# Performance work log

Measured on AMD Instinct MI355X. Metric: run time of the kernel, lower is better.

The kernel has to match this reference:

```python
"""Bidirectional hybrid encoder layer (Hymba-style parallel head groups).

Each layer: one RMSNorm feeds one combined input projection whose columns are
partitioned between two head groups: (A) differential attention with a shared
T5 relative-position bias, and (B) a bidirectional Griffin RG-LRU block (centred
width-4 depthwise conv, forward + backward RG-LRU scans with separate gate/decay
parameters, GeLU output gate). Group outputs are concatenated and passed through
one output projection and a residual add, followed by a pre-normed SwiGLU FFN
with its own residual add. A final RMSNorm closes the trunk.

Inputs:  x (BATCH, SEQ, D_MODEL) float32 plus parameters (see setup_inputs).
Output:  (BATCH, SEQ, D_MODEL).
"""
import math
import jax, jax.numpy as jnp
from jax import lax

D_MODEL = 1024
BATCH = 8
SEQ = 4096
DEPTH = 1

D_ATTN = D_MODEL // 2
D_LRU = D_MODEL - D_ATTN
DIFF_HEAD_DIM = 64
N_DIFF_HEADS = D_ATTN // (2 * DIFF_HEAD_DIM)
DIFF_V_DIM = 2 * DIFF_HEAD_DIM
Q_BLOCK = 128
NUM_BUCKETS = 32
MAX_DISTANCE = 128
LRU_BLOCKS = 8
LRU_BLOCK_DIM = D_LRU // LRU_BLOCKS
CONV_WIDTH = 4
LRU_C = 8.0
D_FF = int(math.ceil(D_MODEL * 8 / 3 / 256) * 256)
D_IN = 3 * D_ATTN + 2 * D_LRU
NORM_EPS = 1e-6


def rms_norm(x, g):
    xf = x.astype(jnp.float32)
    y = xf * lax.rsqrt(jnp.mean(xf * xf, axis=-1, keepdims=True) + NORM_EPS)
    return (y * g.astype(jnp.float32)).astype(x.dtype)


def t5_bucket(rel):
    """Bidirectional T5 bucket of relative distance rel = key_pos - query_pos."""
    half = NUM_BUCKETS // 2
    ret = jnp.where(rel > 0, half, 0)
    n = jnp.abs(rel)
    max_exact = half // 2
    nf = jnp.maximum(n, 1).astype(jnp.float32)
    large = max_exact + (jnp.log(nf / max_exact) / math.log(MAX_DISTANCE / max_exact)
                         * (half - max_exact)).astype(jnp.int32)
    large = jnp.minimum(large, half - 1)
    return ret + jnp.where(n < max_exact, n, large)


def diff_attention(q, k, v, lam, rel_bias, subln_g, lambda_init):
    """q,k: (B,S,D_ATTN) -> heads (H,2,d); v: (B,S,D_ATTN) -> (H,2d). Returns (B,S,D_ATTN)."""
    B, S, _ = q.shape
    H, Dh, Dv = N_DIFF_HEADS, DIFF_HEAD_DIM, DIFF_V_DIM
    nb = S // Q_BLOCK
    q = q.reshape(B, S, H, 2, Dh)
    k = k.reshape(B, S, H, 2, Dh)
    v = v.reshape(B, S, H, Dv).transpose(0, 2, 1, 3)
    k1 = k[:, :, :, 0].transpose(0, 2, 1, 3)
    k2 = k[:, :, :, 1].transpose(0, 2, 1, 3)
    q1b = q[:, :, :, 0].transpose(0, 2, 1, 3).reshape(B, H, nb, Q_BLOCK, Dh).transpose(2, 0, 1, 3, 4)
    q2b = q[:, :, :, 1].transpose(0, 2, 1, 3).reshape(B, H, nb, Q_BLOCK, Dh).transpose(2, 0, 1, 3, 4)
    starts = jnp.arange(nb, dtype=jnp.int32) * Q_BLOCK
    key_pos = jnp.arange(S, dtype=jnp.int32)
    scale = 1.0 / math.sqrt(Dh)
    table = rel_bias.astype(jnp.float32)

    def one_block(args):
        q1_blk, q2_blk, start = args
        q_pos = start + jnp.arange(Q_BLOCK, dtype=jnp.int32)
        bucket = t5_bucket(key_pos[None, :] - q_pos[:, None])
        bias = table[bucket].transpose(2, 0, 1)[None]
        s1 = jnp.einsum('bhqd,bhkd->bhqk', q1_blk, k1).astype(jnp.float32) * scale + bias
        s2 = jnp.einsum('bhqd,bhkd->bhqk', q2_blk, k2).astype(jnp.float32) * scale + bias
        attn = jax.nn.softmax(s1, axis=-1) - lam * jax.nn.softmax(s2, axis=-1)
        return jnp.einsum('bhqk,bhkd->bhqd', attn.astype(v.dtype), v)

    o = lax.map(one_block, (q1b, q2b, starts))
    o = o.transpose(1, 0, 3, 2, 4).reshape(B, S, H, Dv)
    o = rms_norm(o, subln_g) * (1.0 - lambda_init)
    return o.reshape(B, S, H * Dv)


def block_diag_linear(x, w, b):
    """x: (B,S,D_LRU); w: (LRU_BLOCKS, bd, bd); b: (D_LRU,)."""
    B, S, _ = x.shape
    xb = x.reshape(B, S, LRU_BLOCKS, LRU_BLOCK_DIM)
    return jnp.einsum('bsnd,nde->bsne', xb, w).reshape(B, S, D_LRU) + b


def centred_depthwise_conv(x, w, b):
    """Width-4 centred depthwise conv over positions (offsets -2..+1). w: (4, D_LRU)."""
    S = x.shape[1]
    xp = jnp.pad(x, ((0, 0), (CONV_WIDTH // 2, CONV_WIDTH - 1 - CONV_WIDTH // 2), (0, 0)))
    out = sum(xp[:, t:t + S] * w[t] for t in range(CONV_WIDTH))
    return out + b


def rglru_direction(xc, w_r, b_r, w_i, b_i, lam, reverse):
    """One RG-LRU scan over positions. xc: (B,S,D_LRU) float32."""
    r = jax.nn.sigmoid(block_diag_linear(xc, w_r, b_r))
    i = jax.nn.sigmoid(block_diag_linear(xc, w_i, b_i))
    log_a = -LRU_C * r * jax.nn.softplus(-lam)
    a = jnp.exp(log_a)
    u = jnp.sqrt(-jnp.expm1(2.0 * log_a)) * (i * xc)

    def combine(left, right):
        a1, b1 = left
        a2, b2 = right
        return a1 * a2, a2 * b1 + b2

    _, h = lax.associative_scan(combine, (a, u), reverse=reverse, axis=1)
    return h


def bidirectional_rglru_group(xr, gr, conv_w, conv_b, w_rg, b_rg, w_ig, b_ig, lru_lambda):
    xf = xr.astype(jnp.float32)
    xc = centred_depthwise_conv(xf, conv_w.astype(jnp.float32), conv_b.astype(jnp.float32))
    h_fwd = rglru_direction(xc, w_rg[0].astype(jnp.float32), b_rg[0].astype(jnp.float32),
                            w_ig[0].astype(jnp.float32), b_ig[0].astype(jnp.float32),
                            lru_lambda[0].astype(jnp.float32), reverse=False)
    h_bwd = rglru_direction(xc, w_rg[1].astype(jnp.float32), b_rg[1].astype(jnp.float32),
                            w_ig[1].astype(jnp.float32), b_ig[1].astype(jnp.float32),
                            lru_lambda[1].astype(jnp.float32), reverse=True)
    y = jax.nn.gelu(gr.astype(jnp.float32)) * (h_fwd + h_bwd)
    return y.astype(xr.dtype)


def setup_inputs(seed: int = 0) -> dict:
    key = jax.random.key(seed)
    ks = jax.random.split(key, 24)
    f32 = jnp.float32

    def nrm(k, shape, scale):
        return jax.random.normal(k, shape, f32) * scale

    def gain(k, shape):
        return 1.0 + 0.05 * jax.random.normal(k, shape, f32)

    u = jax.random.uniform(ks[13], (DEPTH, 2, D_LRU), f32, 0.9, 0.999)
    a0 = u ** (1.0 / LRU_C)
    lru_lambda = jnp.log(a0) - jnp.log1p(-a0)
    return {
        "x": jax.random.normal(ks[0], (BATCH, SEQ, D_MODEL), f32),
        "attn_norm_g": gain(ks[1], (DEPTH, D_MODEL)),
        "w_in": nrm(ks[2], (DEPTH, D_MODEL, D_IN), D_MODEL ** -0.5),
        "lambda_q1": nrm(ks[3], (DEPTH, DIFF_HEAD_DIM), 0.1),
        "lambda_k1": nrm(ks[4], (DEPTH, DIFF_HEAD_DIM), 0.1),
        "lambda_q2": nrm(ks[5], (DEPTH, DIFF_HEAD_DIM), 0.1),
        "lambda_k2": nrm(ks[6], (DEPTH, DIFF_HEAD_DIM), 0.1),
        "subln_g": gain(ks[7], (DEPTH, DIFF_V_DIM)),
        "rel_bias": nrm(ks[8], (NUM_BUCKETS, N_DIFF_HEADS), 0.5),
        "conv_w": nrm(ks[9], (DEPTH, CONV_WIDTH, D_LRU), CONV_WIDTH ** -0.5),
        "conv_b": nrm(ks[10], (DEPTH, D_LRU), 0.01),
        "w_rg": nrm(ks[11], (DEPTH, 2, LRU_BLOCKS, LRU_BLOCK_DIM, LRU_BLOCK_DIM), LRU_BLOCK_DIM ** -0.5),
        "b_rg": nrm(ks[12], (DEPTH, 2, D_LRU), 0.01),
        "w_ig": nrm(ks[14], (DEPTH, 2, LRU_BLOCKS, LRU_BLOCK_DIM, LRU_BLOCK_DIM), LRU_BLOCK_DIM ** -0.5),
        "b_ig": nrm(ks[15], (DEPTH, 2, D_LRU), 0.01),
        "lru_lambda": lru_lambda,
        "w_out": nrm(ks[16], (DEPTH, D_MODEL, D_MODEL), D_MODEL ** -0.5),
        "ffn_norm_g": gain(ks[17], (DEPTH, D_MODEL)),
        "w_gate": nrm(ks[18], (DEPTH, D_MODEL, D_FF), D_MODEL ** -0.5),
        "w_up": nrm(ks[19], (DEPTH, D_MODEL, D_FF), D_MODEL ** -0.5),
        "w_down": nrm(ks[20], (DEPTH, D_FF, D_MODEL), D_FF ** -0.5),
        "final_norm_g": gain(ks[21], (D_MODEL,)),
    }


def reference(x, attn_norm_g, w_in, lambda_q1, lambda_k1, lambda_q2, lambda_k2, subln_g,
              rel_bias, conv_w, conv_b, w_rg, b_rg, w_ig, b_ig, lru_lambda, w_out,
              ffn_norm_g, w_gate, w_up, w_down, final_norm_g):
    h = x
    for l in range(DEPTH):
        lambda_init = 0.8 - 0.6 * math.exp(-0.3 * l)
        n = rms_norm(h, attn_norm_g[l])
        proj = jnp.einsum('bsd,de->bse', n, w_in[l])
        q, k, v, xr, gr = jnp.split(
            proj, [D_ATTN, 2 * D_ATTN, 3 * D_ATTN, 3 * D_ATTN + D_LRU], axis=-1)
        lam = (jnp.exp(jnp.sum(lambda_q1[l].astype(jnp.float32) * lambda_k1[l].astype(jnp.float32)))
               - jnp.exp(jnp.sum(lambda_q2[l].astype(jnp.float32) * lambda_k2[l].astype(jnp.float32)))
               + lambda_init)
        y_attn = diff_attention(q, k, v, lam, rel_bias, subln_g[l], lambda_init)
        y_lru = bidirectional_rglru_group(xr, gr, conv_w[l], conv_b[l], w_rg[l], b_rg[l],
                                          w_ig[l], b_ig[l], lru_lambda[l])
        mixed = jnp.concatenate([y_attn, y_lru], axis=-1)
        h = h + jnp.einsum('bse,ed->bsd', mixed, w_out[l])
        n2 = rms_norm(h, ffn_norm_g[l])
        g = jnp.einsum('bsd,df->bsf', n2, w_gate[l])
        up = jnp.einsum('bsd,df->bsf', n2, w_up[l])
        h = h + jnp.einsum('bsf,fd->bsd', jax.nn.silu(g) * up, w_down[l])
    return rms_norm(h, final_norm_g)
```

## Files before the change

kernel.hip:

```cpp
#include <hip/hip_runtime.h>
#include <hip/hip_cooperative_groups.h>
#include <cstdio>
#include <cstdint>
#include <cmath>
#define STAGE 4
namespace pg8 {
#define PG8_LAS __attribute__((address_space(3)))
typedef unsigned short bf16_t;
typedef short bf16x8 __attribute__((ext_vector_type(8)));
typedef float f32x4 __attribute__((ext_vector_type(4)));
typedef unsigned u32x4 __attribute__((ext_vector_type(4)));
constexpr int BM = 256, BK = 64, HALF = 128, HTB = HALF * BK * 2  , STAGE_BYTES = 8 * HTB, NXCD = 8, WGM = 8;

__host__ __device__ __forceinline__ int lds_byte(int r, int c) { const int st = (r >> 4) * 2 + (c >> 5), rr = r & 15, cc = c & 31, ob = rr * 64 + cc * 2; return st * 1024 + (ob ^ (((ob >> 9) & 1) << 5)); }
__host__ __device__ __forceinline__ void stage_rc(int b, int& R, int& C) { const int st = b / 1024, sb = b % 1024, swz = sb ^ (((sb >> 9) & 1) << 5); R = (st >> 1) * 16 + swz / 64; C = (st & 1) * 32 + (swz % 64) / 2; }
__host__ __device__ __forceinline__ int perm32(int rho) { const int n = rho >> 4, i = rho & 15; return 8 * (i >> 2) + 4 * n + (i & 3); }

struct Unit { int pm, pn; };
struct Gemm { const bf16_t* A; const bf16_t* Bt; int M, N, K; };

struct StaticOrder {
    int nM, nN, nwg, G, c;
    __host__ __device__ void init(int M, int N, int G_, int c_) { nM = M / BM; nN = N / BM; nwg = nM * nN; G = G_; c = c_; }
    __host__ __device__ bool next(int i, Unit& u) const {
// ... 408 lines not shown
#pragma unroll
    for (int q = 0; q < NR; ++q) { const float rstd = 1.0f / sqrtf(s[q] * (1.f / D) + EPS); u32x2* o8 = (u32x2*)(orow + (size_t)q * D) + lane;
#pragma unroll
        for (int j = 0; j < 4; ++j) { u32x2 w; w.x = cvt_pk_bf16(v[q][j][0] * rstd * gg[j][0], v[q][j][1] * rstd * gg[j][1]); w.y = cvt_pk_bf16(v[q][j][2] * rstd * gg[j][2], v[q][j][3] * rstd * gg[j][3]); o8[64 * j] = w; } }
}

namespace att {
constexpr int NT = S / 64, SLOT = 16384, LDS_K = 0, LDS_V = 3 * SLOT, LDS_OST = 4 * SLOT, LDS_X = 0;
constexpr int LDS_WSF = LDS_MISC, LDS_BIAS = LDS_MISC + 2048, LDS_TOT = LDS_MISC + 3072, LDS_CW = LDS_MISC + 5120;
constexpr int THR = 8;
typedef LAS const char* lds_cptr;
typedef short v4i16_t __attribute__((ext_vector_type(4)));
__device__ __forceinline__ int crow(int r, int hi) { return (r & 3) + 8 * (r >> 2) + 4 * hi; }
__device__ __forceinline__ void glds16(const void* gsrc, unsigned lds_dst) { unsigned keep;
    asm volatile("s_mov_b32 %0, m0\n\ts_mov_b32 m0, %2\n\ts_nop 0\n\tglobal_load_lds_dwordx4 %1, off\n\ts_mov_b32 m0, %0" : "=&s"(keep) : "v"(gsrc), "s"(lds_dst) : "memory"); }
__device__ __forceinline__ s16x4 vtr(lds_cptr p) { return __builtin_bit_cast(s16x4, __builtin_amdgcn_ds_read_tr16_b64_v4i16((LAS v4i16_t*)p)); }
#define ATT_MX3(a, b, c) __builtin_fmaxf(__builtin_fmaxf((a), (b)), (c))
__device__ __forceinline__ float rowmax(const f32x16& p0, const f32x16& p1) {
    float a = ATT_MX3(p0[0], p0[1], p1[0]), b = ATT_MX3(p0[2], p0[3], p1[1]); a = ATT_MX3(a, p1[2], p1[3]);
#pragma unroll
    for (int r = 4; r < 16; r += 4) { a = ATT_MX3(a, p0[r], p0[r + 1]); b = ATT_MX3(b, p0[r + 2], p0[r + 3]); a = ATT_MX3(a, p1[r], p1[r + 1]); b = ATT_MX3(b, p1[r + 2], p1[r + 3]); }
    float m = __builtin_fmaxf(a, b); auto rr = __builtin_amdgcn_permlane32_swap(__float_as_uint(m), __float_as_uint(m), false, false);
    return __builtin_fmaxf(__uint_as_float(rr[0]), __uint_as_float(rr[1]));
}
#define ATT_WAIT_BAR(N) asm volatile("s_waitcnt vmcnt(" #N ") lgkmcnt(0)\n\ts_barrier" ::: "memory")
#define ATT_MFMA(a, b, c) __builtin_amdgcn_mfma_f32_32x32x16_bf16(a, b, c, 0, 0, 0)

template <bool FIRST>
__device__ __forceinline__ void tile_h1(int t, lds_cptr kp, const bf16x8 (&qr)[4], f32x16 (&o)[4], u32x4 (&pw)[4], float& mhat, float& l_reg,
                                        LAS float* wsf, const LAS float* btab, int qrow, int qw0, float c_left, float c_right, int r32, int hi) {
    const int relmin = 64 * t - qw0 - 31, relmax = 64 * t + 63 - qw0;
    const bool band = !(relmax <= -91 || relmin >= 91);
    const float cb = band ? 0.f : (relmin >= 91 ? c_right : c_left);
    f32x16 p0, p1;
    const f32x16 z16 = (f32x16){0.f, 0.f, 0.f, 0.f, 0.f, 0.f, 0.f, 0.f, 0.f, 0.f, 0.f, 0.f, 0.f, 0.f, 0.f, 0.f};
#pragma unroll
    for (int d0 = 0; d0 < 4; ++d0) {
        const bf16x8 k0 = *(const LAS bf16x8*)(kp + d0 * 2048), k1 = *(const LAS bf16x8*)(kp + d0 * 2048 + 512);
        if (d0 == 0) { p0 = ATT_MFMA(k0, qr[0], z16); p1 = ATT_MFMA(k1, qr[0], z16); }
        else { p0 = ATT_MFMA(k0, qr[d0], p0); p1 = ATT_MFMA(k1, qr[d0], p1); }
    }
    if (band) {
        const int relb = 64 * t + 4 * hi - qrow + 128;
#pragma unroll
        for (int r = 0; r < 16; ++r) { const int i0 = relb + (r & 3) + 8 * (r >> 2); const int a0 = i0 < 0 ? 0 : (i0 > 255 ? 255 : i0); const int i1 = i0 + 32; const int a1 = i1 < 0 ? 0 : (i1 > 255 ? 255 : i1);
            p0[r] += btab[a0]; p1[r] += btab[a1]; }
    }
    const float rm = rowmax(p0, p1) + cb;
    if (FIRST) { mhat = rm; }
    else if (__builtin_expect(__any(rm - mhat > (float)THR), 0)) {
        const float dl = __builtin_fmaxf(rm - mhat, 0.f); mhat += dl;
        const float f = __builtin_amdgcn_exp2f(-dl); l_reg *= f;
        if (hi == 0) wsf[r32] = f;
        asm volatile("s_waitcnt lgkmcnt(0)" ::: "memory");
        float fr[16];
#pragma unroll
        for (int r = 0; r < 16; ++r) fr[r] = wsf[crow(r, hi)];
#pragma unroll
        for (int db = 0; db < 4; ++db)
#pragma unroll
            for (int r = 0; r < 16; ++r) o[db][r] *= fr[r];
        asm volatile("s_waitcnt lgkmcnt(0)" ::: "memory");
    }
    const float off = cb - mhat;
    float sacc = 0.f;
#pragma unroll
    for (int r = 0; r < 16; ++r) { p0[r] = __builtin_amdgcn_exp2f(p0[r] + off); p1[r] = __builtin_amdgcn_exp2f(p1[r] + off); sacc += p0[r] + p1[r]; }
    l_reg += sacc;
#pragma unroll
    for (int ks = 0; ks < 4; ++ks) { const f32x16& P = (ks < 2) ? p0 : p1; const int b = 8 * (ks & 1);
        pw[ks] = (u32x4){cvt_pk_bf16(P[b], P[b + 1]), cvt_pk_bf16(P[b + 2], P[b + 3]), cvt_pk_bf16(P[b + 4], P[b + 5]), cvt_pk_bf16(P[b + 6], P[b + 7])}; }
}
__device__ __forceinline__ void tile_h2(lds_cptr vp, f32x16 (&o)[4], const u32x4 (&pw)[4]) {
#pragma unroll
    for (int ks = 0; ks < 4; ++ks)
#pragma unroll
        for (int db = 0; db < 4; ++db) {
            const s16x4 lo = vtr(vp + db * 4096 + ks * 1024), h4 = vtr(vp + db * 4096 + ks * 1024 + 512);
            const bf16x8 vf = (bf16x8){lo[0], lo[1], lo[2], lo[3], h4[0], h4[1], h4[2], h4[3]};
            o[db] = ATT_MFMA(__builtin_bit_cast(bf16x8, pw[ks]), vf, o[db]);
        }
}

__device__ __forceinline__ void attn_unit(int b, int h, int qb, const bf16_t* Q, const bf16_t* KT, const bf16_t* VT, bf16_t* MIXED, LAS unsigned char* lds, float lam, const float* subln_g, const float* rel_bias) {
    const int tid = threadIdx.x, lane = tid & 63, r32 = lane & 31, hi = lane >> 5; const int wid = __builtin_amdgcn_readfirstlane(tid >> 6);
    const int wq = wid & 3, mp = wid >> 2;
    const size_t rowbase = (size_t)b * S; const int q0 = qb * 128, qw0 = q0 + 32 * wq, qrow = qw0 + r32;
    LAS float* btab = (LAS float*)(lds + LDS_BIAS); LAS float* wsf = (LAS float*)(lds + LDS_WSF) + wid * 64;
    if (tid < 256) { const int rel = tid - 128; const int n = rel < 0 ? -rel : rel; int bk; if (n < 8) bk = n; else { bk = 2 + (31 - __clz(n * n)); if (bk > 15) bk = 15; } if (rel > 0) bk += 16;
        btab[tid] = rel_bias[bk * NH + h] * LOG2E; }
    const float c_left = rel_bias[15 * NH + h] * LOG2E, c_right = rel_bias[31 * NH + h] * LOG2E;
    const bf16_t* Qw = Q + (rowbase + qw0) * 512 + h * 128 + mp * 64;
    bf16x8 qr[4];
#pragma unroll
    for (int d0 = 0; d0 < 4; ++d0) qr[d0] = *(const bf16x8*)(Qw + (size_t)r32 * 512 + d0 * 16 + hi * 8);
    const char* k1src = (const char*)KT + ((size_t)((b * 4 + h) * 2) * 64) * 8192 + wid * 1024 + lane * 16;
    const char* k2src = k1src + (size_t)64 * 8192;
    const char* vsrc = (const char*)VT + ((size_t)(b * 4 + h) * 64) * 16384 + wid * 1024 + lane * 16;
    const unsigned lds0 = (unsigned)(uintptr_t)(unsigned char*)lds;
    const unsigned kdst = lds0 + LDS_K + wid * 1024, vdst = lds0 + LDS_V + wid * 1024;
    const lds_cptr kp0 = (lds_cptr)lds + LDS_K + mp * 8192 + hi * 1024 + r32 * 16;
    const lds_cptr vp0 = (lds_cptr)lds + LDS_V + ((lane >> 4) & 1) * 32 + (lane & 3) * 8 + (4 * hi + ((lane & 15) >> 2)) * 64;
#define ATT_DMA_TILE(t, ks_, vs_) do { glds16(k1src + (size_t)(t) * 8192, (unsigned)__builtin_amdgcn_readfirstlane(kdst + (ks_))); glds16(k2src + (size_t)(t) * 8192, (unsigned)__builtin_amdgcn_readfirstlane(kdst + (ks_) + 8192)); \
        glds16(vsrc + (size_t)(t) * 16384, (unsigned)__builtin_amdgcn_readfirstlane(vdst + (vs_))); glds16(vsrc + (size_t)(t) * 16384 + 8192, (unsigned)__builtin_amdgcn_readfirstlane(vdst + (vs_) + 8192)); } while (0)
    ATT_DMA_TILE(0, 0, 0); ATT_DMA_TILE(1, SLOT, SLOT);
    float mhat = 0.f, l_reg = 0.f; f32x16 o[4]; u32x4 pw[4];
#pragma unroll
    for (int db = 0; db < 4; ++db)
#pragma unroll
        for (int r = 0; r < 16; ++r) o[db][r] = 0.f;
    int ksl = 0, ksl2 = 2 * SLOT, vsl = 0, vsl2 = 2 * SLOT, vprev = 0;
#define ATT_ROT() do { ksl = (ksl == 2 * SLOT) ? 0 : ksl + SLOT; ksl2 = (ksl2 == 2 * SLOT) ? 0 : ksl2 + SLOT; vprev = vsl; vsl = (vsl + SLOT) & (4 * SLOT - 1); vsl2 = (vsl2 + SLOT) & (4 * SLOT - 1); } while (0)
#define ATT_H1(FIRST_, t) tile_h1<FIRST_>(t, kp0 + ksl, qr, o, pw, mhat, l_reg, wsf, btab, qrow, qw0, c_left, c_right, r32, hi)
    if (mp == 0) {
        ATT_WAIT_BAR(4); ATT_DMA_TILE(2, ksl2, vsl2); ATT_H1(true, 0); tile_h2(vp0 + vsl, o, pw); ATT_ROT();
        for (int t = 1; t < NT - 2; ++t) { ATT_WAIT_BAR(4); ATT_DMA_TILE(t + 2, ksl2, vsl2); ATT_H1(false, t); tile_h2(vp0 + vsl, o, pw); ATT_ROT(); }
        ATT_WAIT_BAR(4); ATT_H1(false, NT - 2); tile_h2(vp0 + vsl, o, pw); ATT_ROT();
        ATT_WAIT_BAR(0); ATT_H1(false, NT - 1); tile_h2(vp0 + vsl, o, pw);
    } else {
        ATT_WAIT_BAR(4); ATT_DMA_TILE(2, ksl2, vsl2); ATT_H1(true, 0); ATT_ROT();
        for (int t = 1; t < NT - 2; ++t) { ATT_WAIT_BAR(4); ATT_DMA_TILE(t + 2, ksl2, vsl2); tile_h2(vp0 + vprev, o, pw); ATT_H1(false, t); ATT_ROT(); }
        ATT_WAIT_BAR(4); tile_h2(vp0 + vprev, o, pw); ATT_H1(false, NT - 2); ATT_ROT();
        ATT_WAIT_BAR(0); tile_h2(vp0 + vprev, o, pw); ATT_H1(false, NT - 1);
        tile_h2(vp0 + vsl, o, pw);
    }
#undef ATT_H1
    { auto rr = __builtin_amdgcn_permlane32_swap(__float_as_uint(l_reg), __float_as_uint(l_reg), false, false); l_reg = __uint_as_float(rr[0]) + __uint_as_float(rr[1]); }
    const float scale_q = (mp == 0 ? 1.0f : lam) * __builtin_amdgcn_rcpf(l_reg);
    if (hi == 0) wsf[r32] = scale_q;
    asm volatile("s_waitcnt lgkmcnt(0)" ::: "memory");
    float sc[16];
#pragma unroll
    for (int r = 0; r < 16; ++r) sc[r] = wsf[crow(r, hi)];
    asm volatile("s_waitcnt lgkmcnt(0)\n\ts_barrier" ::: "memory");
    LAS float* X = (LAS float*)(lds + LDS_X) + wq * 4096 + lane;
    if (mp == 1) {
#pragma unroll
        for (int db = 0; db < 4; ++db)
#pragma unroll
            for (int r = 0; r < 16; ++r) X[(db * 16 + r) * 64] = o[db][r] * sc[r];
    }
    asm volatile("s_waitcnt lgkmcnt(0)\n\ts_barrier" ::: "memory");
    if (mp == 0) {
        float ss[16];
#pragma unroll
        for (int r = 0; r < 16; ++r) ss[r] = 0.f;
#pragma unroll
        for (int db = 0; db < 4; ++db)
#pragma unroll
            for (int r = 0; r < 16; ++r) { const float d = o[db][r] * sc[r] - X[(db * 16 + r) * 64]; o[db][r] = d; ss[r] += d * d; }
#pragma unroll
        for (int r = 0; r < 16; ++r) {
#pragma unroll
            for (int x = 1; x < 32; x <<= 1) ss[r] += __shfl_xor(ss[r], x);
            ss[r] = __builtin_amdgcn_rsqf(ss[r] * (1.0f / 128.0f) + EPS) * 0.8f;
        }
        LAS bf16_t* stg = (LAS bf16_t*)(lds + LDS_OST) + wq * 4096;
#pragma unroll
        for (int db = 0; db < 4; ++db) { const float g = subln_g[db * 32 + r32];
#pragma unroll
            for (int r = 0; r < 16; ++r) { const unsigned w = cvt_pk_bf16(o[db][r] * ss[r] * g, 0.f); stg[crow(r, hi) * 128 + db * 32 + r32] = (bf16_t)(w & 0xffffu); } }
        asm volatile("s_waitcnt lgkmcnt(0)" ::: "memory");
        bf16_t* Ow = MIXED + (rowbase + qw0) * 1024 + h * 128;
#pragma unroll
        for (int i = 0; i < 8; ++i) { const int row = i * 4 + (lane >> 4), ch = lane & 15; const u32x4 v = *(const LAS u32x4*)(stg + row * 128 + ch * 8); *(u32x4*)(Ow + (size_t)row * 1024 + ch * 8) = v; }
    }
    asm volatile("s_waitcnt vmcnt(0) lgkmcnt(0)\n\ts_barrier" ::: "memory");
#undef ATT_DMA_TILE
#undef ATT_ROT
}
}

namespace lru {
template <int N> __device__ __forceinline__ float dpp_shr(float v, float ident) {
    return __int_as_float(__builtin_amdgcn_update_dpp(__float_as_int(ident), __float_as_int(v), 0x110 + N, 0xF, 0xF, false));
}
#define LRU_MFMA16(a, b, c) __builtin_amdgcn_mfma_f32_16x16x32_bf16(a, b, c, 0, 0, 0)
__device__ __forceinline__ void lru_rows(bf16x8 (&rowv)[2][7], __amdgpu_buffer_rsrc_t xsrd, int dir, int Pb, int ch0) {
#pragma unroll
    for (int k = 0; k < 7; ++k) {
        const int tt = dir ? (S - Pb - k) : (Pb - 2 + k);
#pragma unroll
        for (int ks = 0; ks < 2; ++ks) rowv[ks][k] = __builtin_bit_cast(bf16x8, __builtin_amdgcn_raw_buffer_load_b128(xsrd, (tt * 512 + ch0 + 32 * ks) * 2, 0, 0));
    }
}
__device__ __forceinline__ void lru_item(int b, int cg, const bf16_t* XR, const bf16_t* GR, float* HF, bf16_t* MIXED, LAS unsigned char* lds,
                                         const float* conv_w, const float* conv_b, const float* w_rg, const float* b_rg, const float* w_ig, const float* b_ig, const float* lru_lambda) {
    const int tid = threadIdx.x, lane = tid & 63, p = lane & 15, g = lane >> 4; const int wid = __builtin_amdgcn_readfirstlane(tid >> 6);
    const int n = cg >> 2, e16 = cg & 3, c0 = n * 64 + e16 * 16;
    const size_t rowbase = (size_t)b * S;
    const __amdgpu_buffer_rsrc_t XRb = __builtin_amdgcn_make_buffer_rsrc((void*)(XR + rowbase * 512), (short)0, S * 512 * 2, 0x00020000); const int ch0 = n * 64 + 8 * g;
    LAS float* tot = (LAS float*)(lds + att::LDS_TOT);
    bf16x8 idf;
#pragma unroll
    for (int j = 0; j < 8; ++j) idf[j] = ((8 * g + j) == (16 * (e16 & 1) + p)) ? (short)0x3f80 : (short)0;
    int par = 0;
    LAS float* cwl = (LAS float*)(lds + att::LDS_CW);
    if (tid < 320) { const int j = tid >> 6, c = tid & 63; cwl[tid] = (j < 4) ? conv_w[j * 512 + n * 64 + c] : conv_b[n * 64 + c]; }
    __syncthreads();
    for (int dir = 0; dir < 2; ++dir) {
        bf16x8 wrf[2], wif[2];
#pragma unroll
        for (int ks = 0; ks < 2; ++ks) {
            unsigned wr_[4], wi_[4];
#pragma unroll
            for (int j2 = 0; j2 < 4; ++j2) { const int d = 32 * ks + 8 * g + 2 * j2; const size_t i0 = ((size_t)((dir * 8 + n) * 64 + d)) * 64 + e16 * 16 + p;
                wr_[j2] = cvt_pk_bf16(w_rg[i0], w_rg[i0 + 64]); wi_[j2] = cvt_pk_bf16(w_ig[i0], w_ig[i0 + 64]); }
            wrf[ks] = __builtin_bit_cast(bf16x8, (u32x4){wr_[0], wr_[1], wr_[2], wr_[3]}); wif[ks] = __builtin_bit_cast(bf16x8, (u32x4){wi_[0], wi_[1], wi_[2], wi_[3]});
        }
// ... 119 lines not shown
struct Args { const float* in[22]; float* out; unsigned char* ws; int ph_lo, ph_hi; };
constexpr int N_PHASES = 6;

__global__ void __launch_bounds__(NWAVES * 64, 2) mk_fwd(Args args) {
    extern __shared__ __attribute__((aligned(16))) unsigned char lds_raw[];
    LAS unsigned char* lds = (LAS unsigned char*)lds_raw;
    const int tid = threadIdx.x, lane = tid & 63; const int wave = __builtin_amdgcn_readfirstlane(tid >> 6);
    const int G = gridDim.x, bx = blockIdx.x; const int vcu = (G % 8 == 0) ? (bx % 8) * (G / 8) + bx / 8 : bx;
    unsigned char* ws = args.ws;
    const float* x = args.in[0]; float* out = args.out;
    bf16_t* WIN = (bf16_t*)(ws + WS_WIN); bf16_t* WOUT = (bf16_t*)(ws + WS_WOUT); bf16_t* WGU = (bf16_t*)(ws + WS_WGU); bf16_t* WDN = (bf16_t*)(ws + WS_WDN);
    float* RSS1 = (float*)(ws + WS_RSS1); float* RSS2 = (float*)(ws + WS_RSS2);
    bf16_t* XN = (bf16_t*)(ws + WS_XN); bf16_t* HB = XN;
    bf16_t* Qb = (bf16_t*)(ws + WS_Q); bf16_t* KT = (bf16_t*)(ws + WS_KT); bf16_t* VT = (bf16_t*)(ws + WS_VT); bf16_t* XR = (bf16_t*)(ws + WS_XR); bf16_t* GR = (bf16_t*)(ws + WS_GR);
    float* HF = (float*)(ws + WS_HF); bf16_t* MIXED = (bf16_t*)(ws + WS_MIXED); bf16_t* ACT = (bf16_t*)(ws + WS_ACT);
    const int lo = args.ph_lo, hi = args.ph_hi;
    volatile LAS unsigned* bst = (volatile LAS unsigned*)(lds + LDS_MISC + 8192);
    if (tid == 0) { bst[0] = 0u; bst[1] = 0u; }
    __syncthreads();
    xb::XcdBarrier bar = xb::xcd_barrier_post((unsigned*)ws, bst);
    if (lo > 1000) cooperative_groups::this_grid().sync();
#define IN(k) (lo <= (k) && (k) < hi)
#ifndef REP_PHASE
#define REP_PHASE -1
#endif
#define REPS(k) ((REP_PHASE == (k)) ? 2 : 1)
#define REPSYNC(k, rep) do { if ((rep) + 1 < REPS(k)) xb::xcd_barrier(bar); } while (0)
#define SEAM(k) do { if (IN(k) && IN((k) + 1)) { xb::xcd_barrier(bar); } } while (0)

    if (IN(0)) for (int rep = 0; rep < REPS(0); ++rep) {
        LAS float* scr = (LAS float*)(lds + wave * 16384);
        const int gw = vcu * NWAVES + wave, NGW = G * NWAVES;
        constexpr int I_IN = (D / 64) * (DIN / 32), I_OUT = (D / 64) * (D / 32), I_G = (D / 64) * (DFF / 32), I_DN = (DFF / 64) * (D / 32);
        constexpr int NITEMS = I_IN + I_OUT + 2 * I_G + I_DN;
        for (int it = gw; it < NITEMS; it += NGW) {
            int r = it;
            if (r < I_IN) { p0_transpose_item<0>(args.in[2], D, DIN, WIN, nullptr, scr, r, lane); continue; } r -= I_IN;
            if (r < I_OUT) { p0_transpose_item<0>(args.in[16], D, D, WOUT, nullptr, scr, r, lane); continue; } r -= I_OUT;
            if (r < I_G) { p0_transpose_item<1>(args.in[18], D, DFF, WGU, args.in[17], scr, r, lane); continue; } r -= I_G;
            if (r < I_G) { p0_transpose_item<2>(args.in[19], D, DFF, WGU, args.in[17], scr, r, lane); continue; } r -= I_G;
            p0_transpose_item<0>(args.in[20], DFF, D, WDN, nullptr, scr, r, lane);
        }
        for (int m = gw * 4; m < M; m += NGW * 4) rms_rows_to_bf16<4>(x + (size_t)m * D, args.in[1], XN + (size_t)m * D, lane);
        REPSYNC(0, rep);
    }
    SEAM(0);
    if (IN(1)) for (int rep = 0; rep < REPS(1); ++rep) {
        pg8::Gemm g{XN, WIN, M, DIN, D}; pg8::StaticOrder So; So.init(M, DIN, G, bx);
        pg8::EpiInProj E{Qb, KT, VT, XR, GR, QSCALE};
        pg8::gemm_phase<pg8::EpiInProj, pg8::StaticOrder, true, true>(lds, g, So, E);
        REPSYNC(1, rep);
    }
    SEAM(1);
    if (IN(2)) {
        float lam;
        { float s1 = 0.f, s2 = 0.f; for (int i = 0; i < 64; ++i) { s1 += args.in[3][i] * args.in[4][i]; s2 += args.in[5][i] * args.in[6][i]; } lam = expf(s1) - expf(s2) + 0.2f; }
        for (int rep = 0; rep < REPS(20); ++rep)
        for (int rnd = 0; rnd * G + vcu < NB * NH * 32; ++rnd) {
            const int u = rnd * G + vcu; int b_, h_, qb_;
            if (G == 256) { b_ = vcu >> 5; h_ = rnd; qb_ = vcu & 31; } else { qb_ = u & 31; h_ = (u >> 5) & 3; b_ = u >> 7; }
            att::attn_unit(b_, h_, qb_, Qb, KT, VT, MIXED, lds, lam, args.in[7], args.in[8]);
        }
        for (int rep = 0; rep < REPS(21); ++rep)
        for (int it = vcu; it < NB * 32; it += G) {
            const int b_ = it >> 5, cg = it & 31;
            lru::lru_item(b_, cg, XR, GR, HF, MIXED, lds, args.in[9], args.in[10], args.in[11], args.in[12], args.in[13], args.in[14], args.in[15]);
        }
    }
    SEAM(2);
    if (IN(3)) for (int rep = 0; rep < REPS(3); ++rep) {
        pg8::Gemm g{MIXED, WOUT, M, D, D}; pg8::StaticOrder So; So.init(M, D, G, bx);
        pg8::EpiResid<true, false> E{x, out, HB, RSS1, D};
        pg8::gemm_phase<pg8::EpiResid<true, false>, pg8::StaticOrder, true, true>(lds, g, So, E);
        REPSYNC(3, rep);
    }
    SEAM(3);
    if (IN(4)) for (int rep = 0; rep < REPS(4); ++rep) {
        pg8::Gemm g{HB, WGU, M, 2 * DFF, D}; pg8::StaticOrder So; So.init(M, 2 * DFF, G, bx);
        pg8::EpiGateUp E{ACT, RSS1, DFF, EPS};
        pg8::gemm_phase<pg8::EpiGateUp, pg8::StaticOrder, true, true>(lds, g, So, E);
        REPSYNC(4, rep);
    }
    SEAM(4);
    if (IN(5)) {
        if (G == 256) {
#pragma unroll 1
            for (int half = 0; half < 2; ++half) {
                const size_t r0 = (size_t)half * (M / 2);
                pg8::Gemm g{ACT + r0 * DFF, WDN, M / 2, D, DFF}; pg8::StaticOrder So; So.init(M / 2, D, G, bx);
                pg8::EpiDownNorm E{HB + r0 * D, out + r0 * D, args.in[21], RSS2 + r0 * 4, (unsigned*)ws + 4096 + 64 * 64 * half, D, EPS};
                pg8::gemm_phase<pg8::EpiDownNorm, pg8::StaticOrder, false, true>(lds, g, So, E);
                __syncthreads();
            }
        }
    }
#if REP_PHASE == 99
    for (int i = 0; i < 20; ++i) xb::xcd_barrier(bar);
#endif
#undef IN
#undef SEAM
}
}
namespace dbg {
using namespace mk;
__global__ void __launch_bounds__(256) k_unpack_proj(const bf16_t* Qb, const bf16_t* KT, const bf16_t* VT, const bf16_t* XR, const bf16_t* GR, float* q, float* k, float* v, float* xr, float* gr) {
    const size_t idx = (size_t)blockIdx.x * 256 + threadIdx.x;
    const int c = (int)(idx & 511); const int row = (int)(idx >> 9); const int b = row >> 12, tok = row & 4095, t = tok >> 6, rr = tok & 63;
    q[idx] = bf2f(Qb[idx]) * (1.0f / QSCALE);
    { const int h = c >> 7, w = c & 127, s = w >> 6, d = w & 63, chunk = d >> 3, j = d & 7;
      k[idx] = bf2f(KT[((((size_t)(b * 4 + h) * 2 + s) * 64 + t) * 8 + chunk) * 512 + rr * 8 + j]); }
    { const int h = c >> 7, dv = c & 127, db = dv >> 5, cc = dv & 31;
      v[idx] = bf2f(VT[(((size_t)(b * 4 + h) * 64 + t) * 4 + db) * 2048 + rr * 32 + cc]); }
    xr[idx] = bf2f(XR[idx]); gr[idx] = bf2f(GR[idx]);
}
__global__ void __launch_bounds__(256) k_unpack_bf16(const bf16_t* src, float* dst) { const size_t idx = (size_t)blockIdx.x * 256 + threadIdx.x; dst[idx] = bf2f(src[idx]); }
}

#ifndef STAGE
#define STAGE 4
#endif
static void mk_launch_phases(const mk::Args& a0, int lo, int hi, int grid, hipStream_t stream, bool coop) {
    mk::Args a = a0; a.ph_lo = lo; a.ph_hi = hi;
    if (coop) { void* args[] = {&a}; hipError_t e = hipLaunchCooperativeKernel((const void*)mk::mk_fwd, dim3(grid), dim3(mk::NWAVES * 64), args, mk::LDS_BYTES, stream);
        if (e != hipSuccess) fprintf(stderr, "cooperative launch failed: %s (grid %d)\n", hipGetErrorString(e), grid); }
    else { hipLaunchKernelGGL(mk::mk_fwd, dim3(grid), dim3(mk::NWAVES * 64), mk::LDS_BYTES, stream, a); }
}

extern "C" void kernel_launch(void* const* d_in, const int* in_sizes, int n_in, void* d_out, int out_size, void* d_ws, size_t ws_size, hipStream_t stream) {
    static int grid = 0;
    if (grid == 0) {
        int dev = 0, cus = 0, per_cu = 0;
        hipGetDevice(&dev); hipDeviceGetAttribute(&cus, hipDeviceAttributeMultiprocessorCount, dev);
        if (hipFuncSetAttribute((const void*)mk::mk_fwd, hipFuncAttributeMaxDynamicSharedMemorySize, mk::LDS_BYTES) != hipSuccess) { fprintf(stderr, "hipFuncSetAttribute failed\n"); grid = -1; return; }
        if (hipOccupancyMaxActiveBlocksPerMultiprocessor(&per_cu, (const void*)mk::mk_fwd, mk::NWAVES * 64, mk::LDS_BYTES) != hipSuccess || per_cu < 1) { fprintf(stderr, "occupancy query: %d\n", per_cu); per_cu = 1; }
        (void)hipGetLastError();
        grid = cus * 1;
        if (n_in != 22 || ws_size < 512u * mk::MiB) fprintf(stderr, "kernel_launch: unexpected n_in %d / ws_size %zu\n", n_in, ws_size);
    }
    if (grid < 0) return;
    if (hipMemsetAsync(d_ws, 0, 65536, stream) != hipSuccess) { fprintf(stderr, "memset failed\n"); return; }
    mk::Args a{};
    for (int i = 0; i < 22; ++i) a.in[i] = (const float*)d_in[i];
    a.out = (float*)d_out; a.ws = (unsigned char*)d_ws;
    char* ws = (char*)d_ws; const size_t MiB = 1u << 20;
#if STAGE == 4
    mk_launch_phases(a, 0, mk::N_PHASES, grid, stream, true);
#elif STAGE == 3
    for (int p = 0; p < mk::N_PHASES; ++p) mk_launch_phases(a, p, p + 1, grid, stream, false);
#elif STAGE == 1
    for (int p = 0; p < 2; ++p) mk_launch_phases(a, p, p + 1, grid, stream, false);
    float* q = (float*)(ws + 32 * MiB), *k = (float*)(ws + 256 * MiB), *v = (float*)(ws + 320 * MiB), *xr = (float*)(ws + 384 * MiB), *gr = (float*)(ws + 448 * MiB);
    dbg::k_unpack_proj<<<mk::M * 512 / 256, 256, 0, stream>>>((const mk::bf16_t*)(ws + mk::WS_Q), (const mk::bf16_t*)(ws + mk::WS_KT), (const mk::bf16_t*)(ws + mk::WS_VT), (const mk::bf16_t*)(ws + mk::WS_XR), (const mk::bf16_t*)(ws + mk::WS_GR), q, k, v, xr, gr);
    float* mixed = (float*)(ws + 96 * MiB);
    nv::naive_mid(d_in, q, k, v, xr, gr, mixed, stream);
    nv::naive_tail(d_in, mixed, (float*)d_out, (float*)(ws + 0), (float*)(ws + 128 * MiB), stream);
#elif STAGE == 2
    for (int p = 0; p < 3; ++p) mk_launch_phases(a, p, p + 1, grid, stream, false);
    float* mixed = (float*)(ws + 0);
    dbg::k_unpack_bf16<<<mk::M * 1024 / 256, 256, 0, stream>>>((const mk::bf16_t*)(ws + mk::WS_MIXED), mixed);
    nv::naive_tail(d_in, mixed, (float*)d_out, (float*)(ws + 0), (float*)(ws + 128 * MiB), stream);
#endif
}
```

Before: 1.401 ms.

## Software-pipeline attention inner loop interleaving QK, softmax and PV across tiles

Restructures the differential-attention inner loop so that every wave software-pipelines across K/V tiles. The QK^T MFMAs of tile t are interleaved with the bf16 packing of tile t-1's probabilities, and the PV MFMAs are interleaved with the bias add, max reduction and exp2 of the current tile. Scores are double-buffered in registers, K/V fragments are prefetched three deep, and sched_barrier fences keep the instruction order fixed. The goal is to hide MFMA and transcendental latency behind each other, replacing the old split where the two wave groups ran different half-step orders. It raises register pressure and relies on hand-placed scheduling. Phase 5 also gets the same rep loop used for per-phase timing.

```diff
diff --git a/kernel.hip b/kernel.hip
--- a/kernel.hip
+++ b/kernel.hip
@@ -514,6 +514,10 @@
         }
 }
 
+struct VFrag { s16x4 lo, hi; };
+template <int I> __device__ __forceinline__ VFrag vload(lds_cptr vp) {
+    constexpr int off_ = (I & 3) * 4096 + (I >> 2) * 1024; VFrag f; f.lo = vtr(vp + off_); f.hi = vtr(vp + off_ + 512); return f;
+}
 __device__ __forceinline__ void attn_unit(int b, int h, int qb, const bf16_t* Q, const bf16_t* KT, const bf16_t* VT, bf16_t* MIXED, LAS unsigned char* lds, float lam, const float* subln_g, const float* rel_bias) {
     const int tid = threadIdx.x, lane = tid & 63, r32 = lane & 31, hi = lane >> 5; const int wid = __builtin_amdgcn_readfirstlane(tid >> 6);
     const int wq = wid & 3, mp = wid >> 2;
@@ -543,20 +547,102 @@
         for (int r = 0; r < 16; ++r) o[db][r] = 0.f;
     int ksl = 0, ksl2 = 2 * SLOT, vsl = 0, vsl2 = 2 * SLOT, vprev = 0;
 #define ATT_ROT() do { ksl = (ksl == 2 * SLOT) ? 0 : ksl + SLOT; ksl2 = (ksl2 == 2 * SLOT) ? 0 : ksl2 + SLOT; vprev = vsl; vsl = (vsl + SLOT) & (4 * SLOT - 1); vsl2 = (vsl2 + SLOT) & (4 * SLOT - 1); } while (0)
-#define ATT_H1(FIRST_, t) tile_h1<FIRST_>(t, kp0 + ksl, qr, o, pw, mhat, l_reg, wsf, btab, qrow, qw0, c_left, c_right, r32, hi)
-    if (mp == 0) {
-        ATT_WAIT_BAR(4); ATT_DMA_TILE(2, ksl2, vsl2); ATT_H1(true, 0); tile_h2(vp0 + vsl, o, pw); ATT_ROT();
-        for (int t = 1; t < NT - 2; ++t) { ATT_WAIT_BAR(4); ATT_DMA_TILE(t + 2, ksl2, vsl2); ATT_H1(false, t); tile_h2(vp0 + vsl, o, pw); ATT_ROT(); }
-        ATT_WAIT_BAR(4); ATT_H1(false, NT - 2); tile_h2(vp0 + vsl, o, pw); ATT_ROT();
-        ATT_WAIT_BAR(0); ATT_H1(false, NT - 1); tile_h2(vp0 + vsl, o, pw);
-    } else {
-        ATT_WAIT_BAR(4); ATT_DMA_TILE(2, ksl2, vsl2); ATT_H1(true, 0); ATT_ROT();
-        for (int t = 1; t < NT - 2; ++t) { ATT_WAIT_BAR(4); ATT_DMA_TILE(t + 2, ksl2, vsl2); tile_h2(vp0 + vprev, o, pw); ATT_H1(false, t); ATT_ROT(); }
-        ATT_WAIT_BAR(4); tile_h2(vp0 + vprev, o, pw); ATT_H1(false, NT - 2); ATT_ROT();
-        ATT_WAIT_BAR(0); tile_h2(vp0 + vprev, o, pw); ATT_H1(false, NT - 1);
-        tile_h2(vp0 + vsl, o, pw);
-    }
-#undef ATT_H1
+#define ATT_SB() __builtin_amdgcn_sched_barrier(0)
+#define ATT_PIN(x) asm volatile("" : "+v"(x))
+#define ATT_F(T0, T1, e) (((e) < 16) ? T0[(e) & 15] : T1[(e) & 15])
+#define ATT_KRD(f) (*(const LAS bf16x8*)(kp_ + ((f) >> 1) * 2048 + ((f) & 1) * 512))
+    const f32x16 z16 = (f32x16){0.f, 0.f, 0.f, 0.f, 0.f, 0.f, 0.f, 0.f, 0.f, 0.f, 0.f, 0.f, 0.f, 0.f, 0.f, 0.f};
+#define ATT_GA(C0, C1, P0, P1, f) do { \
+        if (((f) & 1) == 0) C0 = ATT_MFMA(kq[(f) % 3], qr[(f) >> 1], ((f) < 2) ? z16 : C0); else C1 = ATT_MFMA(kq[(f) % 3], qr[(f) >> 1], ((f) < 2) ? z16 : C1); \
+        if ((f) + 3 < 8) kq[(f) % 3] = ATT_KRD((f) + 3); \
+        sacc += ATT_F(P0, P1, 4 * (f)); sacc += ATT_F(P0, P1, 4 * (f) + 1); sacc += ATT_F(P0, P1, 4 * (f) + 2); sacc += ATT_F(P0, P1, 4 * (f) + 3); ATT_PIN(sacc); \
+        pw[(f) >> 1][2 * ((f) & 1)] = cvt_pk_bf16(ATT_F(P0, P1, 4 * (f)), ATT_F(P0, P1, 4 * (f) + 1)); pw[(f) >> 1][2 * ((f) & 1) + 1] = cvt_pk_bf16(ATT_F(P0, P1, 4 * (f) + 2), ATT_F(P0, P1, 4 * (f) + 3)); ATT_PIN(pw[(f) >> 1]); \
+        ATT_SB(); } while (0)
+#define ATT_VRD(I) vload<(I) & 15>(vp_)
+#define ATT_GBF(I, FILL) do { \
+        { const VFrag& vv = vq[(I) % 3]; const bf16x8 vf = (bf16x8){vv.lo[0], vv.lo[1], vv.lo[2], vv.lo[3], vv.hi[0], vv.hi[1], vv.hi[2], vv.hi[3]}; \
+          o[(I) & 3] = ATT_MFMA(__builtin_bit_cast(bf16x8, pw[(I) >> 2]), vf, o[(I) & 3]); } \
+        if ((I) + 3 < 16) vq[(I) % 3] = ATT_VRD((I) + 3); \
+        FILL; ATT_SB(); } while (0)
+#define ATT_EX(C0, C1, e) do { if ((e) < 16) { C0[(e) & 15] = __builtin_amdgcn_exp2f(C0[(e) & 15] + off); } else { C1[(e) & 15] = __builtin_amdgcn_exp2f(C1[(e) & 15] + off); } } while (0)
+#define ATT_EX3(C0, C1, e) do { ATT_EX(C0, C1, e); ATT_EX(C0, C1, (e) + 1); ATT_EX(C0, C1, (e) + 2); ATT_PIN(C0); ATT_PIN(C1); } while (0)
+#define ATT_EX2(C0, C1, e) do { ATT_EX(C0, C1, e); ATT_EX(C0, C1, (e) + 1); ATT_PIN(C0); ATT_PIN(C1); } while (0)
+#define ATT_MX3(a, b, c) __builtin_fmaxf(__builtin_fmaxf((a), (b)), (c))
+#define ATT_BIAS(C0, C1, t) \
+        const int relmin_ = 64 * (t) - qw0 - 31, relmax_ = 64 * (t) + 63 - qw0; const bool band_ = !(relmax_ <= -91 || relmin_ >= 91); const float cb_ = band_ ? 0.f : (relmin_ >= 91 ? c_right : c_left); \
+        if (band_) { const int relb_ = 64 * (t) + 4 * hi - qrow + 128; \
+            _Pragma("unroll") for (int r = 0; r < 16; ++r) { const int i0 = relb_ + (r & 3) + 8 * (r >> 2); const int a0 = i0 < 0 ? 0 : (i0 > 255 ? 255 : i0); const int i1 = i0 + 32; const int a1 = i1 < 0 ? 0 : (i1 > 255 ? 255 : i1); \
+                C0[r] += btab[a0]; C1[r] += btab[a1]; } }
+#define ATT_MAXP(C0, C1, g) do { if ((g) == 0) { ma_ = ATT_MX3(C0[0], C0[1], C1[0]); mb_ = ATT_MX3(C0[2], C0[3], C1[1]); ma_ = ATT_MX3(ma_, C1[2], C1[3]); } \
+        else { ma_ = ATT_MX3(ma_, C0[4 * (g)], C0[4 * (g) + 1]); mb_ = ATT_MX3(mb_, C0[4 * (g) + 2], C0[4 * (g) + 3]); ma_ = ATT_MX3(ma_, C1[4 * (g)], C1[4 * (g) + 1]); mb_ = ATT_MX3(mb_, C1[4 * (g) + 2], C1[4 * (g) + 3]); } \
+        ATT_PIN(ma_); ATT_PIN(mb_); } while (0)
+#define ATT_DECIDE2(FIRST_) do { float rm_ = __builtin_fmaxf(ma_, mb_); { auto rr = __builtin_amdgcn_permlane32_swap(__float_as_uint(rm_), __float_as_uint(rm_), false, false); rm_ = __builtin_fmaxf(__uint_as_float(rr[0]), __uint_as_float(rr[1])); } \
+        rm_ += cb_; resc = false; \
+        if (FIRST_) { mhat = rm_; } \
+        else if (__builtin_expect(__any(rm_ - mhat > (float)THR), 0)) { const float dl_ = __builtin_fmaxf(rm_ - mhat, 0.f); mhat += dl_; const float f_ = __builtin_amdgcn_exp2f(-dl_); l_reg *= f_; if (hi == 0) wsf[r32] = f_; resc = true; } \
+        off = cb_ - mhat; ATT_SB(); } while (0)
+#define ATT_RESC() do { if (resc) { asm volatile("s_waitcnt lgkmcnt(0)" ::: "memory"); float fr_[16]; \
+        _Pragma("unroll") for (int r = 0; r < 16; ++r) fr_[r] = wsf[crow(r, hi)]; \
+        _Pragma("unroll") for (int db = 0; db < 4; ++db) _Pragma("unroll") for (int r = 0; r < 16; ++r) o[db][r] *= fr_[r]; \
+        asm volatile("s_waitcnt lgkmcnt(0)" ::: "memory"); } } while (0)
+#define ATT_STEP(C0, C1, P0, P1, t) do { \
+        const lds_cptr kp_ = kp0 + ksl; const lds_cptr vp_ = vp0 + vprev; float sacc = 0.f, ma_, mb_; \
+        kq[0] = ATT_KRD(0); kq[1] = ATT_KRD(1); kq[2] = ATT_KRD(2); ATT_SB(); \
+        ATT_GA(C0, C1, P0, P1, 0); ATT_GA(C0, C1, P0, P1, 1); ATT_GA(C0, C1, P0, P1, 2); ATT_GA(C0, C1, P0, P1, 3); \
+        vq[0] = ATT_VRD(0); vq[1] = ATT_VRD(1); vq[2] = ATT_VRD(2); ATT_SB(); \
+        ATT_GA(C0, C1, P0, P1, 4); ATT_GA(C0, C1, P0, P1, 5); ATT_GA(C0, C1, P0, P1, 6); ATT_GA(C0, C1, P0, P1, 7); \
+        l_reg += sacc; \
+        ATT_BIAS(C0, C1, t) ATT_SB(); \
+        ATT_GBF(0, ATT_MAXP(C0, C1, 0)); ATT_GBF(1, ATT_MAXP(C0, C1, 1)); ATT_GBF(2, ATT_MAXP(C0, C1, 2)); ATT_GBF(3, ATT_MAXP(C0, C1, 3)); \
+        ATT_DECIDE2(false); \
+        ATT_GBF(4, ATT_EX3(C0, C1, 0)); ATT_GBF(5, ATT_EX3(C0, C1, 3)); ATT_GBF(6, ATT_EX3(C0, C1, 6)); ATT_GBF(7, ATT_EX3(C0, C1, 9)); \
+        ATT_GBF(8, ATT_EX3(C0, C1, 12)); ATT_GBF(9, ATT_EX3(C0, C1, 15)); ATT_GBF(10, ATT_EX3(C0, C1, 18)); ATT_GBF(11, ATT_EX3(C0, C1, 21)); \
+        ATT_GBF(12, ATT_EX2(C0, C1, 24)); ATT_GBF(13, ATT_EX2(C0, C1, 26)); ATT_GBF(14, ATT_EX2(C0, C1, 28)); ATT_GBF(15, ATT_EX2(C0, C1, 30)); \
+        ATT_RESC(); ATT_ROT(); } while (0)
+    f32x16 sa0, sa1, sb0, sb1; bf16x8 kq[3]; VFrag vq[3]; float off = 0.f; bool resc = false;
+    ATT_WAIT_BAR(4); ATT_DMA_TILE(2, ksl2, vsl2);
+    { const lds_cptr kp_ = kp0 + ksl;
+#pragma unroll
+      for (int d0 = 0; d0 < 4; ++d0) { const bf16x8 k0 = ATT_KRD(2 * d0), k1 = ATT_KRD(2 * d0 + 1);
+          if (d0 == 0) { sa0 = ATT_MFMA(k0, qr[0], z16); sa1 = ATT_MFMA(k1, qr[0], z16); } else { sa0 = ATT_MFMA(k0, qr[d0], sa0); sa1 = ATT_MFMA(k1, qr[d0], sa1); } }
+      float ma_, mb_; ATT_BIAS(sa0, sa1, 0) ATT_MAXP(sa0, sa1, 0); ATT_MAXP(sa0, sa1, 1); ATT_MAXP(sa0, sa1, 2); ATT_MAXP(sa0, sa1, 3); ATT_DECIDE2(true);
+#pragma unroll
+      for (int r = 0; r < 16; ++r) { sa0[r] = __builtin_amdgcn_exp2f(sa0[r] + off); sa1[r] = __builtin_amdgcn_exp2f(sa1[r] + off); }
+      ATT_ROT(); }
+    for (int t = 1; t < NT - 3; t += 2) {
+        ATT_WAIT_BAR(4); ATT_DMA_TILE(t + 2, ksl2, vsl2); ATT_STEP(sb0, sb1, sa0, sa1, t);
+        ATT_WAIT_BAR(4); ATT_DMA_TILE(t + 3, ksl2, vsl2); ATT_STEP(sa0, sa1, sb0, sb1, t + 1);
+    }
+    ATT_WAIT_BAR(4); ATT_DMA_TILE(NT - 1, ksl2, vsl2); ATT_STEP(sb0, sb1, sa0, sa1, NT - 3);
+    ATT_WAIT_BAR(4); ATT_STEP(sa0, sa1, sb0, sb1, NT - 2);
+    ATT_WAIT_BAR(0); ATT_STEP(sb0, sb1, sa0, sa1, NT - 1);
+    { float sacc = 0.f;
+#pragma unroll
+      for (int r = 0; r < 16; ++r) sacc += sb0[r] + sb1[r];
+      l_reg += sacc;
+#pragma unroll
+      for (int g = 0; g < 16; ++g) pw[g >> 2][g & 3] = cvt_pk_bf16(ATT_F(sb0, sb1, 2 * g), ATT_F(sb0, sb1, 2 * g + 1));
+      const lds_cptr vp_ = vp0 + vprev;
+#pragma unroll
+      for (int ks = 0; ks < 4; ++ks)
+#pragma unroll
+          for (int db = 0; db < 4; ++db) { const s16x4 lo = vtr(vp_ + db * 4096 + ks * 1024), h4 = vtr(vp_ + db * 4096 + ks * 1024 + 512);
+              const bf16x8 vf = (bf16x8){lo[0], lo[1], lo[2], lo[3], h4[0], h4[1], h4[2], h4[3]}; o[db] = ATT_MFMA(__builtin_bit_cast(bf16x8, pw[ks]), vf, o[db]); } }
+#undef ATT_STEP
+#undef ATT_RESC
+#undef ATT_DECIDE2
+#undef ATT_MAXP
+#undef ATT_BIAS
+#undef ATT_EX2
+#undef ATT_EX3
+#undef ATT_EX
+#undef ATT_GBF
+#undef ATT_GA
+#undef ATT_VRD
+#undef ATT_KRD
+#undef ATT_F
+#undef ATT_PIN
+#undef ATT_SB
     { auto rr = __builtin_amdgcn_permlane32_swap(__float_as_uint(l_reg), __float_as_uint(l_reg), false, false); l_reg = __uint_as_float(rr[0]) + __uint_as_float(rr[1]); }
     const float scale_q = (mp == 0 ? 1.0f : lam) * __builtin_amdgcn_rcpf(l_reg);
     if (hi == 0) wsf[r32] = scale_q;
@@ -842,7 +928,7 @@
         REPSYNC(4, rep);
     }
     SEAM(4);
-    if (IN(5)) {
+    if (IN(5)) for (int rep = 0; rep < REPS(5); ++rep) {
         if (G == 256) {
 #pragma unroll 1
             for (int half = 0; half < 2; ++half) {
@@ -853,6 +939,7 @@
                 __syncthreads();
             }
         }
+        REPSYNC(5, rep);
     }
 #if REP_PHASE == 99
     for (int i = 0; i < 20; ++i) xb::xcd_barrier(bar);
```

Result: no change. 1.380 ms (-1.5%).
